# Performance work log

Hardware: AMD Instinct MI355X
Metric: run time of the kernel (lower is better)

## Reference

```python
"""Hybrid bidirectional encoder trunk (DEPTH layers), run on two request groups with shared weights.

Each layer: h = RMSNorm(x); one combined input projection of h is partitioned into three parallel
head groups: (A) a multi-scale centred pooling mixer (4 channel groups, windows 2/4/8/16),
(B) bidirectional grouped-query self-attention with per-head RMS-normalised q/k and 2-D axial rotary
positions on a GRID_W-wide token grid, swept in 128-query blocks, and (C) 4-head cross-attention into
256 memory tokens. Every group has its own SiLU gate path from the same projection. Gated group outputs
are concatenated, passed through one output projection, RMS-normalised (sandwich norm) and added to x.

Inputs:  x_prompt (BATCH, SEQ, D_MODEL), x_sample (DEC_BATCH, DEC_SEQ, D_MODEL),
         mem_prompt (BATCH, 256, D_MODEL), mem_sample (DEC_BATCH, 256, D_MODEL), per-layer stacked weights.
Outputs: (y_prompt (BATCH, SEQ, D_MODEL), y_sample (DEC_BATCH, DEC_SEQ, D_MODEL)).
"""
import jax, jax.numpy as jnp
from jax import lax
import numpy as np

D_MODEL = 1024
BATCH = 16
SEQ = 2048
DEPTH = 2
DEC_BATCH = 4
DEC_SEQ = 4096

GRID_W = 64
N_MEM = 256
HEAD_DIM = 64
N_HEADS = 8
N_KV_HEADS = 2
ATTN_W = N_HEADS * HEAD_DIM
KV_W = N_KV_HEADS * HEAD_DIM
POOL_W = 256
POOL_WINDOWS = (2, 4, 8, 16)
POOL_GROUP = POOL_W // len(POOL_WINDOWS)
N_XHEADS = 4
XATTN_W = N_XHEADS * HEAD_DIM
MIX_W = POOL_W + ATTN_W + XATTN_W
IN_W = 2 * POOL_W + 2 * ATTN_W + 2 * KV_W + 2 * XATTN_W
Q_BLOCK = 128
ROPE_THETA = 10000.0
ROPE_PAIRS = HEAD_DIM // 4
EPS = 1e-6


def rms_norm(x, g):
    xf = x.astype(jnp.float32)
    y = xf * lax.rsqrt(jnp.mean(xf * xf, axis=-1, keepdims=True) + EPS)
    return (y * g.astype(jnp.float32)).astype(x.dtype)


def axial_rope(T):
    rows = T // GRID_W
    row = jnp.repeat(jnp.arange(rows), GRID_W).astype(jnp.float32)
    col = jnp.tile(jnp.arange(GRID_W), rows).astype(jnp.float32)
    freqs = ROPE_THETA ** (-jnp.arange(ROPE_PAIRS, dtype=jnp.float32) / ROPE_PAIRS)
    ang = jnp.stack([row[:, None] * freqs, col[:, None] * freqs], axis=1)
    return jnp.cos(ang), jnp.sin(ang)


def apply_rope(x, cos, sin):
    B, T, H, D = x.shape
    xr = x.astype(jnp.float32).reshape(B, T, H, 2, 2, ROPE_PAIRS)
    a, b = xr[..., 0, :], xr[..., 1, :]
    c, s = cos[None, :, None], sin[None, :, None]
    out = jnp.stack([a * c - b * s, b * c + a * s], axis=-2)
    return out.reshape(B, T, H, D).astype(x.dtype)


def multiscale_pool(u, pool_w, pool_scale):
    B, T, _ = u.shape
    uf = u.astype(jnp.float32)
    cs = jnp.concatenate([jnp.zeros((B, 1, POOL_W), jnp.float32), jnp.cumsum(uf, axis=1)], axis=1)
    t = jnp.arange(T)
    outs = []
    for g, w in enumerate(POOL_WINDOWS):
        lo = jnp.clip(t - w // 2, 0, T)
        hi = jnp.clip(t + w - w // 2, 0, T)
        sl = slice(g * POOL_GROUP, (g + 1) * POOL_GROUP)
        csg = cs[:, :, sl]
        cnt = (hi - lo).astype(jnp.float32)[None, :, None]
        mean = (jnp.take(csg, hi, axis=1) - jnp.take(csg, lo, axis=1)) / cnt
        d = (mean - uf[:, :, sl]).astype(u.dtype)
        outs.append(jnp.einsum('btc,cd->btd', d, pool_w[g]))
    return jnp.concatenate(outs, axis=-1) * pool_scale


def block_self_attention(q, k, v):
    B, T, H, D = q.shape
    G = H // N_KV_HEADS
    nb = T // Q_BLOCK
    qb = q.reshape(B, nb, Q_BLOCK, N_KV_HEADS, G, D).transpose(1, 0, 2, 3, 4, 5)
    scale = D ** -0.5

    def one_block(qblk):
        s = jnp.einsum('bqkgd,bskd->bkgqs', qblk, k, preferred_element_type=jnp.float32) * scale
        p = jax.nn.softmax(s, axis=-1)
        return jnp.einsum('bkgqs,bskd->bqkgd', p.astype(v.dtype), v)

    o = lax.map(one_block, qb)
    return o.transpose(1, 0, 2, 3, 4, 5).reshape(B, T, H * D)


def memory_attention(q, k, v):
    B, T, XH, D = q.shape
    s = jnp.einsum('bthd,bmhd->bhtm', q, k, preferred_element_type=jnp.float32) * (D ** -0.5)
    p = jax.nn.softmax(s, axis=-1)
    return jnp.einsum('bhtm,bmhd->bthd', p.astype(v.dtype), v).reshape(B, T, XH * D)


SPLITS = [int(i) for i in np.cumsum([POOL_W, POOL_W, ATTN_W, KV_W, KV_W, ATTN_W, XATTN_W])]


def hybrid_layer(x, mem, cos, sin, norm_pre, norm_post, w_in, pool_w, pool_scale,
                 q_norm, k_norm, mem_norm, w_mem_kv, w_out):
    B, T, _ = x.shape
    h = rms_norm(x, norm_pre)
    z = jnp.einsum('btd,de->bte', h, w_in)
    u_pool, g_pool, q, k, v, g_attn, q_x, g_x = jnp.split(z, SPLITS, axis=-1)

    pool_out = multiscale_pool(u_pool, pool_w, pool_scale) * jax.nn.silu(g_pool)

    q = apply_rope(rms_norm(q.reshape(B, T, N_HEADS, HEAD_DIM), q_norm), cos, sin)
    k = apply_rope(rms_norm(k.reshape(B, T, N_KV_HEADS, HEAD_DIM), k_norm), cos, sin)
    v = v.reshape(B, T, N_KV_HEADS, HEAD_DIM)
    attn_out = block_self_attention(q, k, v) * jax.nn.silu(g_attn)

    mh = rms_norm(mem, mem_norm)
    kv_m = jnp.einsum('bmd,de->bme', mh, w_mem_kv)
    k_m, v_m = jnp.split(kv_m, [XATTN_W], axis=-1)
    M = mem.shape[1]
    x_out = memory_attention(q_x.reshape(B, T, N_XHEADS, HEAD_DIM),
                             k_m.reshape(B, M, N_XHEADS, HEAD_DIM),
                             v_m.reshape(B, M, N_XHEADS, HEAD_DIM)) * jax.nn.silu(g_x)

    mix = jnp.concatenate([pool_out, attn_out, x_out], axis=-1)
    y = jnp.einsum('bte,ed->btd', mix, w_out)
    return x + rms_norm(y, norm_post)


def run_trunk(x, mem, norm_pre, norm_post, w_in, pool_w, pool_scale,
              q_norm, k_norm, mem_norm, w_mem_kv, w_out):
    cos, sin = axial_rope(x.shape[1])
    for l in range(DEPTH):
        x = hybrid_layer(x, mem, cos, sin, norm_pre[l], norm_post[l], w_in[l], pool_w[l], pool_scale[l],
                         q_norm[l], k_norm[l], mem_norm[l], w_mem_kv[l], w_out[l])
    return x


def setup_inputs(seed: int = 0) -> dict:
    key = jax.random.key(seed)
    ks = jax.random.split(key, 16)
    f32 = jnp.float32

    def gain(k, shape):
        return 1.0 + 0.02 * jax.random.normal(k, shape, f32)

    return {
        "x_prompt": jax.random.normal(ks[0], (BATCH, SEQ, D_MODEL), f32),
        "x_sample": jax.random.normal(ks[1], (DEC_BATCH, DEC_SEQ, D_MODEL), f32),
        "mem_prompt": jax.random.normal(ks[2], (BATCH, N_MEM, D_MODEL), f32),
        "mem_sample": jax.random.normal(ks[3], (DEC_BATCH, N_MEM, D_MODEL), f32),
        "norm_pre": gain(ks[4], (DEPTH, D_MODEL)),
        "norm_post": gain(ks[5], (DEPTH, D_MODEL)),
        "w_in": jax.random.normal(ks[6], (DEPTH, D_MODEL, IN_W), f32) * D_MODEL ** -0.5,
        "pool_w": jax.random.normal(ks[7], (DEPTH, len(POOL_WINDOWS), POOL_GROUP, POOL_GROUP), f32) * POOL_GROUP ** -0.5,
        "pool_scale": 1.0 + 0.1 * jax.random.normal(ks[8], (DEPTH, POOL_W), f32),
        "q_norm": gain(ks[9], (DEPTH, HEAD_DIM)),
        "k_norm": gain(ks[10], (DEPTH, HEAD_DIM)),
        "mem_norm": gain(ks[11], (DEPTH, D_MODEL)),
        "w_mem_kv": jax.random.normal(ks[12], (DEPTH, D_MODEL, 2 * XATTN_W), f32) * D_MODEL ** -0.5,
        "w_out": jax.random.normal(ks[13], (DEPTH, MIX_W, D_MODEL), f32) * MIX_W ** -0.5,
    }


def reference(x_prompt, x_sample, mem_prompt, mem_sample, norm_pre, norm_post, w_in, pool_w, pool_scale,
              q_norm, k_norm, mem_norm, w_mem_kv, w_out):
    y_prompt = run_trunk(x_prompt, mem_prompt, norm_pre, norm_post, w_in, pool_w, pool_scale,
                         q_norm, k_norm, mem_norm, w_mem_kv, w_out)
    y_sample = run_trunk(x_sample, mem_sample, norm_pre, norm_post, w_in, pool_w, pool_scale,
                         q_norm, k_norm, mem_norm, w_mem_kv, w_out)
    return (y_prompt, y_sample)
```

## Files before the change

kernel.hip:

```cpp
#include <hip/hip_runtime.h>
#include <hip/hip_cooperative_groups.h>
#include <stdint.h>
#include <cstdio>
namespace cg = cooperative_groups;

typedef unsigned short bf16_t;
typedef short bf16x8 __attribute__((ext_vector_type(8)));
typedef float f32x4 __attribute__((ext_vector_type(4)));
typedef float f32x16 __attribute__((ext_vector_type(16)));
typedef unsigned u32x4 __attribute__((ext_vector_type(4)));
typedef unsigned u32x2 __attribute__((ext_vector_type(2)));
typedef __bf16 bf16x2_t __attribute__((ext_vector_type(2)));
typedef float f32x2_t __attribute__((ext_vector_type(2)));
#define DI __device__ __forceinline__

constexpr int NTOK = 49152;
constexpr int NPROMPT = 32768;
constexpr int DM = 1024;
constexpr int INW = 2304;
constexpr int NMEMTOK = 5120;
constexpr int DEPTH = 2;
constexpr float EPS = 1e-6f;
constexpr float L2E = 1.4426950408889634f;

// ... 284 lines not shown
                bf16_t* rowp = e.C + (size_t)(tok_w + ai * 128 + m * 16) * 1024 + col_p;
#pragma unroll
                for (int bj = 0; bj < 2; ++bj) {
                    const f32x4 v0 = acc[ai][bj][m][0], v1 = acc[ai][bj][m][1];
                    u32x4 o; o.x = pk_bf16(v0[0], v0[1]); o.y = pk_bf16(v0[2], v0[3]); o.z = pk_bf16(v1[0], v1[1]); o.w = pk_bf16(v1[2], v1[3]);
                    *(u32x4*)(rowp + bj * 128) = o;
                }
            }
    } else if (MODE == 2) {
        if (n0 == 0) {
#pragma unroll
            for (int ai = 0; ai < 2; ++ai)
#pragma unroll
                for (int m = 0; m < 4; ++m) {
                    bf16_t* rowp = e.C + (size_t)(tok_w + ai * 128 + m * 16) * 256 + col_p;
#pragma unroll
                    for (int bj = 0; bj < 2; ++bj) {
                        const f32x4 v0 = acc[ai][bj][m][0], v1 = acc[ai][bj][m][1];
                        u32x4 o; o.x = pk_bf16(v0[0], v0[1]); o.y = pk_bf16(v0[2], v0[3]); o.z = pk_bf16(v1[0], v1[1]); o.w = pk_bf16(v1[2], v1[3]);
                        *(u32x4*)(rowp + bj * 128) = o;
                    }
                }
        } else {
#pragma unroll
            for (int ai = 0; ai < 2; ++ai)
#pragma unroll
                for (int m = 0; m < 4; ++m) {
                    const int mt0 = m0 + wr_e * 64 + ai * 128 + m * 16, b = mt0 >> 8, mm0 = mt0 & 255;
#pragma unroll
                    for (int bj = 0; bj < 2; ++bj) {
                        const int f0 = bj * 128 + wc_e * 32, hx = f0 >> 6, d0 = f0 & 63;
                        store_T16x32(acc[ai][bj][m][0], acc[ai][bj][m][1], smem + 3 * 16384 + 8192 + wave_e * 1024,
                                     e.VT + ((size_t)(b * 4 + hx) * 64 + d0) * 256 + mm0, 256, fr_e, fq_e, tid_e & 63);
                    }
                }
        }
    } else {
        const bool has_qk = (n0 >= 512 && n0 < 1152);
        float* ssx = (float*)(smem + 3 * 16384);
        if (has_qk) {
#pragma unroll
            for (int ai = 0; ai < 2; ++ai)
#pragma unroll
                for (int bj = 0; bj < 2; ++bj)
#pragma unroll
                    for (int m = 0; m < 4; ++m) {
                        float ss = 0.f;
#pragma unroll
                        for (int n = 0; n < 2; ++n)
#pragma unroll
                            for (int j = 0; j < 4; ++j) ss += acc[ai][bj][m][n][j] * acc[ai][bj][m][n][j];
                        ss = x16_add(ss); ss = x32_add(ss);
                        if (fq_e == 0) ssx[((wave_e * 2 + ai) * 2 + bj) * 64 + m * 16 + fr_e] = ss;
                    }
            __syncthreads();
        }
#pragma unroll
        for (int bj = 0; bj < 2; ++bj) {
            const int cb = n0 + bj * 128 + wc_e * 32;
            const int c64 = cb & ~63;
            if (c64 >= 512 && c64 < 1152) {
                const bool isq = c64 < 1024;
                const float* gn = (isq ? e.qn : e.kn) + (wc_e & 1) * 32 + 4 * fq_e;
                const float osc = isq ? 0.125f * L2E : 1.0f;
                const f32x4 g0 = *(const f32x4*)(gn), g1 = *(const f32x4*)(gn + 16);
#pragma unroll
                for (int ai = 0; ai < 2; ++ai)
#pragma unroll
                    for (int m = 0; m < 4; ++m) {
                        const int tok = tok_w + ai * 128 + m * 16;
                        const float ss = ssx[((wave_e * 2 + ai) * 2 + bj) * 64 + m * 16 + fr_e] + ssx[(((wave_e ^ 1) * 2 + ai) * 2 + bj) * 64 + m * 16 + fr_e];
                        const float rinv = rsqrtf(ss * (1.0f / 64.0f) + EPS);
                        const int t = (tok < NPROMPT) ? (tok & 2047) : (tok & 4095);
                        const int ridx = (wc_e & 1) ? (t & 63) : (t >> 6);
                        const f32x4* rt = (const f32x4*)(e.rope + (ridx * 16 + 4 * fq_e) * 2);
                        const f32x4 r01 = rt[0], r23 = rt[1];
                        const float rc[4] = {r01[0], r01[2], r23[0], r23[2]}, rs[4] = {r01[1], r01[3], r23[1], r23[3]};
                        float oa[4], ob[4];
#pragma unroll
                        for (int j = 0; j < 4; ++j) {
                            const float a = acc[ai][bj][m][0][j] * rinv * g0[j], b = acc[ai][bj][m][1][j] * rinv * g1[j];
                            oa[j] = (a * rc[j] - b * rs[j]) * osc; ob[j] = (b * rc[j] + a * rs[j]) * osc;
                        }
                        bf16_t* rowp = e.C + (size_t)tok * INW + cb + 4 * fq_e;
                        u32x2 w0, w1; w0.x = pk_bf16(oa[0], oa[1]); w0.y = pk_bf16(oa[2], oa[3]); w1.x = pk_bf16(ob[0], ob[1]); w1.y = pk_bf16(ob[2], ob[3]);
                        *(u32x2*)(rowp) = w0; *(u32x2*)(rowp + 16) = w1;
                    }
            } else if (c64 >= 1152 && c64 < 1280) {
#pragma unroll
                for (int ai = 0; ai < 2; ++ai)
#pragma unroll
                    for (int m = 0; m < 4; ++m) {
                        const int tok0 = m0 + wr_e * 64 + ai * 128 + m * 16;
                        const int f0 = cb - 1152, kvh = f0 >> 6, d0 = f0 & 63;
                        bf16_t* bp; size_t T;
                        if (tok0 < NPROMPT) { const int b = tok0 >> 11, t = tok0 & 2047; T = 2048; bp = e.VT + ((size_t)(b * 2 + kvh) * 64 + d0) * 2048 + t; }
                        else { const int b = (tok0 - NPROMPT) >> 12, t = tok0 & 4095; T = 4096; bp = e.VT + (size_t)NPROMPT * 128 + ((size_t)(b * 2 + kvh) * 64 + d0) * 4096 + t; }
                        store_T16x32(acc[ai][bj][m][0], acc[ai][bj][m][1], smem + 3 * 16384 + 8192 + wave_e * 1024, bp, T, fr_e, fq_e, tid_e & 63);
                    }
            } else {
                const int kind = (c64 < 256) ? 0 : ((c64 >= 1792 && c64 < 2048) ? 2 : 1);
#pragma unroll
                for (int ai = 0; ai < 2; ++ai)
#pragma unroll
                    for (int m = 0; m < 4; ++m) {
                        bf16_t* rowp = e.C + (size_t)(tok_w + ai * 128 + m * 16) * INW + cb + 8 * fq_e;
                        float v[8];
#pragma unroll
                        for (int n = 0; n < 2; ++n)
#pragma unroll
                            for (int j = 0; j < 4; ++j) { const float x = acc[ai][bj][m][n][j]; v[4 * n + j] = (kind == 0) ? x : ((kind == 2) ? x * (0.125f * L2E) : silu_f(x)); }
                        u32x4 o; o.x = pk_bf16(v[0], v[1]); o.y = pk_bf16(v[2], v[3]); o.z = pk_bf16(v[4], v[5]); o.w = pk_bf16(v[6], v[7]);
                        *(u32x4*)(rowp) = o;
                    }
            }
        }
    }
}

#define SB_() __builtin_amdgcn_sched_barrier(0)
#define KFRAG(KS, KB) (*(const bf16x8*)(kp + (KB) * 4096 + k_off + ((((KS) * 2 + h) ^ kswz) << 4)))
#define VFRAG(KK, DB) (*(const bf16x8*)(vp + (DB) * 4096 + v_off + ((((KK) * 2 + h) ^ vswz) << 4)))
#define EXP4(S, I0) { _Pragma("unroll") for (int i_ = (I0); i_ < (I0) + 4; ++i_) { S[i_] = __builtin_amdgcn_exp2f(S[i_] - mb); rs += S[i_]; } }
#define EXP4F(S, I0) { f32x2_t a_ = {S[(I0)], S[(I0) + 1]}, b_ = {S[(I0) + 2], S[(I0) + 3]}; \
        a_ = a_ - (f32x2_t){mb, mb}; b_ = b_ - (f32x2_t){mb, mb}; \
        S[(I0)] = __builtin_amdgcn_exp2f(a_.x); S[(I0) + 1] = __builtin_amdgcn_exp2f(a_.y); S[(I0) + 2] = __builtin_amdgcn_exp2f(b_.x); S[(I0) + 3] = __builtin_amdgcn_exp2f(b_.y); \
        rs2 += (f32x2_t){S[(I0)], S[(I0) + 1]} + (f32x2_t){S[(I0) + 2], S[(I0) + 3]}; }
#define EXPQ(S, I0) { if (FIXM) EXP4F(S, I0) else EXP4(S, I0) }
#define PACK8(S, I0) ({ u32x4 t_; t_.x = pk_bf16(S[(I0)], S[(I0) + 1]); t_.y = pk_bf16(S[(I0) + 2], S[(I0) + 3]); t_.z = pk_bf16(S[(I0) + 4], S[(I0) + 5]); t_.w = pk_bf16(S[(I0) + 6], S[(I0) + 7]); __builtin_bit_cast(bf16x8, t_); })
DI float max8(const f32x16& s, int i0, float mx) {
    mx = fmaxf(fmaxf(mx, s[i0]), s[i0 + 1]); mx = fmaxf(fmaxf(mx, s[i0 + 2]), s[i0 + 3]);
    mx = fmaxf(fmaxf(mx, s[i0 + 4]), s[i0 + 5]); mx = fmaxf(fmaxf(mx, s[i0 + 6]), s[i0 + 7]);
    return mx;
}
#define EXP2F(S, I0) { S[(I0)] = __builtin_amdgcn_exp2f(S[(I0)]); S[(I0) + 1] = __builtin_amdgcn_exp2f(S[(I0) + 1]); rs += S[(I0)] + S[(I0) + 1]; \
        asm volatile("" : "+v"(S[(I0)]), "+v"(S[(I0) + 1]), "+v"(rs)); }
#define PIN1(X) asm volatile("" : "+v"(X))
template <bool DO_PV, bool DO_QK>
DI void attn_step_fix(f32x16& s0, f32x16& s1, f32x16& n0, f32x16& n1, const bf16x8 (&pp)[4], bf16x8 (&pc)[4],
                      f32x16& o0, f32x16& o1, const float m, float& lsum, const bf16x8 (&qf)[4],
                      const unsigned char* kp, const unsigned char* vp, int k_off, int kswz, int v_off, int vswz, int h) {
    bf16x8 va0, vb0, va1, vb1, va2, vb2, va3, vb3, ka0, kb0, ka1, kb1, ka2, kb2, ka3, kb3;
    float rs = 0.f;
    if (DO_PV) { va0 = VFRAG(0, 0); vb0 = VFRAG(0, 1); va1 = VFRAG(1, 0); vb1 = VFRAG(1, 1); }
    EXP2F(s0, 0);  if (DO_PV) { o0 = mfma32(va0, pp[0], o0); va2 = VFRAG(2, 0); vb2 = VFRAG(2, 1); }
    EXP2F(s0, 2);  if (DO_PV) { o1 = mfma32(vb0, pp[0], o1); va3 = VFRAG(3, 0); vb3 = VFRAG(3, 1); }
    EXP2F(s0, 4);  if (DO_PV) { o0 = mfma32(va1, pp[1], o0); } if (DO_QK) { ka0 = KFRAG(0, 0); kb0 = KFRAG(0, 1); }
    EXP2F(s0, 6);  if (DO_PV) { o1 = mfma32(vb1, pp[1], o1); } if (DO_QK) { ka1 = KFRAG(1, 0); kb1 = KFRAG(1, 1); }
    EXP2F(s0, 8);  if (DO_PV) { o0 = mfma32(va2, pp[2], o0); }
    EXP2F(s0, 10); if (DO_PV) { o1 = mfma32(vb2, pp[2], o1); } pc[0] = PACK8(s0, 0); PIN1(pc[0]);
    EXP2F(s0, 12); if (DO_PV) { o0 = mfma32(va3, pp[3], o0); }
    EXP2F(s0, 14); if (DO_PV) { o1 = mfma32(vb3, pp[3], o1); }
    EXP2F(s1, 0);  if (DO_QK) { n0 = mfma32(ka0, qf[0], (f32x16){0.f, 0.f, 0.f, 0.f, 0.f, 0.f, 0.f, 0.f, 0.f, 0.f, 0.f, 0.f, 0.f, 0.f, 0.f, 0.f}); ka2 = KFRAG(2, 0); kb2 = KFRAG(2, 1); } pc[1] = PACK8(s0, 8); PIN1(pc[1]);
    EXP2F(s1, 2);  if (DO_QK) { n1 = mfma32(kb0, qf[0], (f32x16){0.f, 0.f, 0.f, 0.f, 0.f, 0.f, 0.f, 0.f, 0.f, 0.f, 0.f, 0.f, 0.f, 0.f, 0.f, 0.f}); ka3 = KFRAG(3, 0); kb3 = KFRAG(3, 1); }
    EXP2F(s1, 4);  if (DO_QK) { n0 = mfma32(ka1, qf[1], n0); }
    EXP2F(s1, 6);  if (DO_QK) { n1 = mfma32(kb1, qf[1], n1); }
    EXP2F(s1, 8);  if (DO_QK) { n0 = mfma32(ka2, qf[2], n0); } pc[2] = PACK8(s1, 0); PIN1(pc[2]);
    EXP2F(s1, 10); if (DO_QK) { n1 = mfma32(kb2, qf[2], n1); }
    EXP2F(s1, 12); if (DO_QK) { n0 = mfma32(ka3, qf[3], n0); }
    EXP2F(s1, 14); if (DO_QK) { n1 = mfma32(kb3, qf[3], n1); } pc[3] = PACK8(s1, 8); PIN1(pc[3]);
    lsum += rs;

}
template <bool DO_PV, bool DO_QK, bool FIXM>
DI void attn_step(f32x16& s0, f32x16& s1, f32x16& n0, f32x16& n1, const bf16x8 (&pp)[4], bf16x8 (&pc)[4],
                  f32x16& o0, f32x16& o1, float& m, float& lsum, const bf16x8 (&qf)[4],
                  const unsigned char* kp, const unsigned char* vp, int k_off, int kswz, int v_off, int vswz, int h) {
    if (FIXM) { attn_step_fix<DO_PV, DO_QK>(s0, s1, n0, n1, pp, pc, o0, o1, m, lsum, qf, kp, vp, k_off, kswz, v_off, vswz, h); return; }
    bf16x8 va0, vb0, va1, vb1, va2, vb2, va3, vb3, ka0, kb0, ka1, kb1, ka2, kb2, ka3, kb3;
// ... 109 lines not shown
    lds_barrier();
    *(u32x4*)(smem + 16384 + st_off) = pre.k0; *(u32x4*)(smem + 16384 + 8192 + st_off) = pre.k1;
    *(u32x4*)(smem + st_off) = pre.s0k; *(u32x4*)(smem + 8192 + st_off) = pre.s0v;
    A_LOAD(1);
    lds_barrier();
    {
        const unsigned char* kp = smem + 16384;
        sa0 = mfma32(KFRAG(0, 0), qf[0], (f32x16){0.f, 0.f, 0.f, 0.f, 0.f, 0.f, 0.f, 0.f, 0.f, 0.f, 0.f, 0.f, 0.f, 0.f, 0.f, 0.f});
        sa1 = mfma32(KFRAG(0, 1), qf[0], (f32x16){0.f, 0.f, 0.f, 0.f, 0.f, 0.f, 0.f, 0.f, 0.f, 0.f, 0.f, 0.f, 0.f, 0.f, 0.f, 0.f});
#pragma unroll
        for (int ks = 1; ks < 4; ++ks) { sa0 = mfma32(KFRAG(ks, 0), qf[ks], sa0); sa1 = mfma32(KFRAG(ks, 1), qf[ks], sa1); }
    }
    attn_step<false, true, FIXM>(sa0, sa1, sb0, sb1, pb, pa, o0, o1, m, lsum, qf, smem + 16384 + 8192, smem, k_off, kswz, v_off, vswz, h);
    lds_barrier();
    for (int t = 1; t < nt - 1; t += 2) {
        A_STORE(16384);
        A_LOAD(t + 1);
        SB_();
        attn_step<true, true, FIXM>(sb0, sb1, sa0, sa1, pa, pb, o0, o1, m, lsum, qf, smem, smem + 8192, k_off, kswz, v_off, vswz, h);
        lds_barrier();
        A_STORE(0);
        A_LOAD(t + 2);
        SB_();
        attn_step<true, true, FIXM>(sa0, sa1, sb0, sb1, pb, pa, o0, o1, m, lsum, qf, smem + 16384, smem + 16384 + 8192, k_off, kswz, v_off, vswz, h);
        lds_barrier();
    }
    A_STORE(16384);
    const bf16_t* gp = G + (size_t)(wave * 32 + r) * INW + 8 * h;
    u32x4 gw[4];
#pragma unroll
    for (int pp = 0; pp < 4; ++pp) gw[pp] = *(const u32x4*)(gp + 16 * pp);
    attn_prefetch(pre, nQ, nK, nVT, nldv, tid);
    SB_();
    attn_step<true, false, FIXM>(sb0, sb1, sa0, sa1, pa, pb, o0, o1, m, lsum, qf, smem, smem + 8192, k_off, kswz, v_off, vswz, h);
    lds_barrier();
    {
        const unsigned char* vp = smem + 16384 + 8192;
#pragma unroll
        for (int kk = 0; kk < 4; ++kk) { o0 = mfma32(VFRAG(kk, 0), pb[kk], o0); o1 = mfma32(VFRAG(kk, 1), pb[kk], o1); }
    }
#undef A_LOAD
#undef A_STORE
    const float lt = x32_add(lsum);
    const float inv = 1.0f / lt;
    bf16_t* op = O + (size_t)(wave * 32 + r) * 1024 + 8 * h;
    *(u32x4*)(op) = o_pair_wide(o0, 0, inv, gw[0]);
    *(u32x4*)(op + 16) = o_pair_wide(o0, 2, inv, gw[1]);
    *(u32x4*)(op + 32) = o_pair_wide(o1, 0, inv, gw[2]);
    *(u32x4*)(op + 48) = o_pair_wide(o1, 2, inv, gw[3]);
}

DI void cross_item(const bf16_t* __restrict__ Q, const bf16_t* __restrict__ K, const bf16_t* __restrict__ VT,
                   bf16_t* __restrict__ O, const bf16_t* __restrict__ G, unsigned char* smem) {
    const int tid = opaque_tid(), lane = tid & 63, wave = tid >> 6;
    const int r = lane & 31, h = lane >> 5;
    bf16x8 qf[4];
    {
        const bf16_t* qp = Q + (size_t)(wave * 32 + r) * INW + h * 8;
#pragma unroll
        for (int ks = 0; ks < 4; ++ks) qf[ks] = *(const bf16x8*)(qp + ks * 16);
    }
    const int lrow = tid >> 3, lc = tid & 7;
    const int st_off = lrow * 128 + ((lc ^ ((lrow >> 1) & 7)) << 4);
    {
        u32x4 kk[4], vv[4];
#pragma unroll
        for (int i = 0; i < 4; ++i) { kk[i] = *(const u32x4*)(K + (size_t)(lrow + 64 * i) * 256 + lc * 8); vv[i] = *(const u32x4*)(VT + (size_t)lrow * 256 + (i * 8 + lc) * 8); }
        __syncthreads();
#pragma unroll
        for (int i = 0; i < 4; ++i) { *(u32x4*)(smem + i * 16384 + st_off) = kk[i]; *(u32x4*)(smem + i * 16384 + 8192 + st_off) = vv[i]; }
    }
    const bf16_t* gp = G + (size_t)(wave * 32 + r) * INW + 8 * h;
    u32x4 gw[4];
#pragma unroll
    for (int pp = 0; pp < 4; ++pp) gw[pp] = *(const u32x4*)(gp + 16 * pp);
    __syncthreads();
    const int pr = (r & ~12) | ((r & 4) << 1) | ((r & 8) >> 1);
    const int kswz = (pr >> 1) & 7, vswz = (r >> 1) & 7;
    const int k_off = pr * 128, v_off = r * 128;
    f32x16 o0, o1;
#pragma unroll
    for (int i = 0; i < 16; ++i) { o0[i] = 0.f; o1[i] = 0.f; }
    float m = -1e30f, lsum = 0.f;
#pragma unroll 1
    for (int kt = 0; kt < 4; ++kt) {
        const unsigned char* kp = smem + kt * 16384;
        const unsigned char* vp = kp + 8192;
        f32x16 s0, s1;
        s0 = mfma32(KFRAG(0, 0), qf[0], (f32x16){0.f, 0.f, 0.f, 0.f, 0.f, 0.f, 0.f, 0.f, 0.f, 0.f, 0.f, 0.f, 0.f, 0.f, 0.f, 0.f});
        s1 = mfma32(KFRAG(0, 1), qf[0], (f32x16){0.f, 0.f, 0.f, 0.f, 0.f, 0.f, 0.f, 0.f, 0.f, 0.f, 0.f, 0.f, 0.f, 0.f, 0.f, 0.f});
#pragma unroll
        for (int ks = 1; ks < 4; ++ks) { s0 = mfma32(KFRAG(ks, 0), qf[ks], s0); s1 = mfma32(KFRAG(ks, 1), qf[ks], s1); }
        float mx = s0[0];
        mx = max8(s0, 0, mx); mx = max8(s0, 8, mx); mx = max8(s1, 0, mx); mx = max8(s1, 8, mx);
        mx = xhalf_max(mx);
        const float mnew = fmaxf(m, mx);
        const float alpha = __builtin_amdgcn_exp2f(m - mnew);
        m = mnew;
        const float mb = mnew;
        float rs = 0.f;
#pragma unroll
        for (int i = 0; i < 16; ++i) { s0[i] = __builtin_amdgcn_exp2f(s0[i] - mb); s1[i] = __builtin_amdgcn_exp2f(s1[i] - mb); rs += s0[i] + s1[i]; }
        lsum = lsum * alpha + rs;
#pragma unroll
        for (int i = 0; i < 16; ++i) { o0[i] *= alpha; o1[i] *= alpha; }
        bf16x8 pf[4];
        pf[0] = PACK8(s0, 0); pf[1] = PACK8(s0, 8); pf[2] = PACK8(s1, 0); pf[3] = PACK8(s1, 8);
#pragma unroll
        for (int kk2 = 0; kk2 < 4; ++kk2) { o0 = mfma32(VFRAG(kk2, 0), pf[kk2], o0); o1 = mfma32(VFRAG(kk2, 1), pf[kk2], o1); }
    }
    const float lt = x32_add(lsum);
    const float inv = 1.0f / lt;
    bf16_t* op = O + (size_t)(wave * 32 + r) * 1024 + 8 * h;
    *(u32x4*)(op) = o_pair_wide(o0, 0, inv, gw[0]);
    *(u32x4*)(op + 16) = o_pair_wide(o0, 2, inv, gw[1]);
    *(u32x4*)(op + 32) = o_pair_wide(o1, 0, inv, gw[2]);
    *(u32x4*)(op + 48) = o_pair_wide(o1, 2, inv, gw[3]);
}

DI void pool_item(const bf16_t* __restrict__ Z, const bf16_t* __restrict__ PWT, const float* __restrict__ pscale, bf16_t* __restrict__ MIX,
                  int tokg0, unsigned char* smem) {
    const int tid = opaque_tid(), lane = tid & 63, wave = tid >> 6;
    const int T = (tokg0 < NPROMPT) ? 2048 : 4096;
    const int t0 = tokg0 & (T - 1);
    constexpr int RS = 528;
    const int g = wave & 3, half = 1 << g;
    const int r16 = lane & 15, q4 = lane >> 4;
    const bf16_t* pw = PWT + (size_t)g * 4096 + r16 * 64 + q4 * 8;
    bf16x8 wfr[4][2]; f32x4 psr[4]; u32x2 ggr[2][4];
#pragma unroll
    for (int fi = 0; fi < 4; ++fi) {
        psr[fi] = *(const f32x4*)(pscale + g * 64 + fi * 16 + 4 * q4);
#pragma unroll
        for (int ks = 0; ks < 2; ++ks) wfr[fi][ks] = *(const bf16x8*)(pw + fi * 16 * 64 + ks * 32);
#pragma unroll
        for (int t2 = 0; t2 < 2; ++t2) ggr[t2][fi] = *(const u32x2*)(Z + ((size_t)tokg0 + ((wave >> 2) * 2 + t2) * 16 + r16) * INW + 256 + g * 64 + fi * 16 + 4 * q4);
    }
    __syncthreads();
    for (int id = tid; id < 80 * 32; id += 512) {
        const int rr = id >> 5, c = id & 31;
        const int t = t0 - 8 + rr;
        u32x4 v = (u32x4){0u, 0u, 0u, 0u};
        if (t >= 0 && t < T) v = *(const u32x4*)(Z + (size_t)(tokg0 - 8 + rr) * INW + c * 8);
        *(u32x4*)(smem + rr * RS + c * 16) = v;
    }
    __syncthreads();
    {
        const int th = wave >> 2;
        bf16x8 df[2][2];
#pragma unroll
        for (int t2 = 0; t2 < 2; ++t2)
#pragma unroll
            for (int ks = 0; ks < 2; ++ks) {
                const int tl = (th * 2 + t2) * 16 + r16, t = t0 + tl;
                const int lo = max(t - half, 0), hi = min(t + half, T);
                const float icnt = 1.0f / (float)(hi - lo);
                float s[8];
#pragma unroll
                for (int j = 0; j < 8; ++j) s[j] = 0.f;
                const unsigned char* bp = smem + (tl + 8 - half) * RS + (g * 64 + ks * 32 + q4 * 8) * 2;
                for (int j = 0; j < 2 * half; ++j) {
                    const u32x4 v = *(const u32x4*)(bp + j * RS);
                    s[0] += bflo(v.x); s[1] += bfhi(v.x); s[2] += bflo(v.y); s[3] += bfhi(v.y);
                    s[4] += bflo(v.z); s[5] += bfhi(v.z); s[6] += bflo(v.w); s[7] += bfhi(v.w);
                }
                const u32x4 c = *(const u32x4*)(bp + half * RS);
                u32x4 o;
                o.x = pk_bf16(s[0] * icnt - bflo(c.x), s[1] * icnt - bfhi(c.x));
                o.y = pk_bf16(s[2] * icnt - bflo(c.y), s[3] * icnt - bfhi(c.y));
                o.z = pk_bf16(s[4] * icnt - bflo(c.z), s[5] * icnt - bfhi(c.z));
                o.w = pk_bf16(s[6] * icnt - bflo(c.w), s[7] * icnt - bfhi(c.w));
                df[t2][ks] = __builtin_bit_cast(bf16x8, o);
            }
        f32x4 acc[4][2];
#pragma unroll
        for (int i = 0; i < 4; ++i)
#pragma unroll
            for (int j = 0; j < 2; ++j) acc[i][j] = (f32x4){0.f, 0.f, 0.f, 0.f};
#pragma unroll
        for (int fi = 0; fi < 4; ++fi)
#pragma unroll
            for (int ks = 0; ks < 2; ++ks) {
                const bf16x8 wf = wfr[fi][ks];
#pragma unroll
                for (int t2 = 0; t2 < 2; ++t2) acc[fi][t2] = mfma16(wf, df[t2][ks], acc[fi][t2]);
            }
#pragma unroll
        for (int t2 = 0; t2 < 2; ++t2) {
            const size_t tok = (size_t)tokg0 + (th * 2 + t2) * 16 + r16;
#pragma unroll
            for (int fi = 0; fi < 4; ++fi) {
                const int n = g * 64 + fi * 16 + 4 * q4;
                const f32x4 ps = psr[fi];
                const u32x2 gg = ggr[t2][fi];
                u32x2 w;
                w.x = pk_bf16(acc[fi][t2][0] * ps[0] * bflo(gg.x), acc[fi][t2][1] * ps[1] * bfhi(gg.x));
                w.y = pk_bf16(acc[fi][t2][2] * ps[2] * bflo(gg.y), acc[fi][t2][3] * ps[3] * bfhi(gg.y));
                *(u32x2*)(MIX + tok * 1024 + n) = w;
            }
        }
    }
}

struct PostIn { u32x4 yv[2]; f32x4 xv[4]; };
DI PostIn post_row_load(const float* __restrict__ xsrc, const bf16_t* __restrict__ yh, int lane) {
    PostIn r;
#pragma unroll
    for (int j = 0; j < 2; ++j) r.yv[j] = *(const u32x4*)(yh + j * 512 + lane * 8);
#pragma unroll
    for (int j = 0; j < 2; ++j) { r.xv[2 * j] = *(const f32x4*)(xsrc + j * 512 + lane * 8); r.xv[2 * j + 1] = *(const f32x4*)(xsrc + j * 512 + lane * 8 + 4); }
    return r;
}
DI void post_row_finish(const PostIn& in, bf16_t* __restrict__ yh, const float* __restrict__ gpost, const float* __restrict__ gpre_next,
                        float* __restrict__ xdst, bool last, int lane) {
    u32x4 yv[2]; f32x4 xv[4];
#pragma unroll
    for (int j = 0; j < 2; ++j) yv[j] = in.yv[j];
#pragma unroll
    for (int j = 0; j < 4; ++j) xv[j] = in.xv[j];
    float y[16];
#pragma unroll
    for (int j = 0; j < 2; ++j) {
        y[8 * j + 0] = bflo(yv[j].x); y[8 * j + 1] = bfhi(yv[j].x); y[8 * j + 2] = bflo(yv[j].y); y[8 * j + 3] = bfhi(yv[j].y);
        y[8 * j + 4] = bflo(yv[j].z); y[8 * j + 5] = bfhi(yv[j].z); y[8 * j + 6] = bflo(yv[j].w); y[8 * j + 7] = bfhi(yv[j].w);
    }
    float ss = 0.f;
#pragma unroll
    for (int i = 0; i < 16; ++i) ss += y[i] * y[i];
    ss = wave_sum(ss);
    const float r = rsqrtf(ss * (1.0f / 1024.0f) + EPS);
    float xn[16]; float ss2 = 0.f;
#pragma unroll
    for (int j = 0; j < 2; ++j) {
        const f32x4 g0 = *(const f32x4*)(gpost + j * 512 + lane * 8), g1 = *(const f32x4*)(gpost + j * 512 + lane * 8 + 4);
#pragma unroll
        for (int i = 0; i < 4; ++i) {
            xn[8 * j + i] = xv[2 * j][i] + y[8 * j + i] * r * g0[i];
            xn[8 * j + 4 + i] = xv[2 * j + 1][i] + y[8 * j + 4 + i] * r * g1[i];
        }
    }
#pragma unroll
    for (int i = 0; i < 16; ++i) ss2 += xn[i] * xn[i];
#pragma unroll
    for (int j = 0; j < 2; ++j) {
        *(f32x4*)(xdst + j * 512 + lane * 8) = (f32x4){xn[8 * j], xn[8 * j + 1], xn[8 * j + 2], xn[8 * j + 3]};
        *(f32x4*)(xdst + j * 512 + lane * 8 + 4) = (f32x4){xn[8 * j + 4], xn[8 * j + 5], xn[8 * j + 6], xn[8 * j + 7]};
    }
    if (!last) {
        ss2 = wave_sum(ss2);
        const float r2 = rsqrtf(ss2 * (1.0f / 1024.0f) + EPS);
#pragma unroll
        for (int j = 0; j < 2; ++j) {
            const f32x4 g0 = *(const f32x4*)(gpre_next + j * 512 + lane * 8), g1 = *(const f32x4*)(gpre_next + j * 512 + lane * 8 + 4);
            u32x4 o;
            o.x = pk_bf16(xn[8 * j] * r2 * g0[0], xn[8 * j + 1] * r2 * g0[1]);
            o.y = pk_bf16(xn[8 * j + 2] * r2 * g0[2], xn[8 * j + 3] * r2 * g0[3]);
            o.z = pk_bf16(xn[8 * j + 4] * r2 * g1[0], xn[8 * j + 5] * r2 * g1[1]);
            o.w = pk_bf16(xn[8 * j + 6] * r2 * g1[2], xn[8 * j + 7] * r2 * g1[3]);
            *(u32x4*)(yh + j * 512 + lane * 8) = o;
        }
    }
}

#define XB_TMO      128
#define XB_XCNT(j)  (256  + 64 * (j))
#define XB_XSUB(j)  (1280 + 64 * (j))
#define XB_XGEN(j)  (2304 + 64 * (j))
#define XB_TOP      3328
#define XB_TOPGEN   3392
#define XCD_BAR_WORDS 3456
#define XB_SPIN_CAP (1u << 18)
#define LAS __attribute__((address_space(3)))
DI unsigned xb_ld(unsigned* p)              { return __hip_atomic_load(p, __ATOMIC_RELAXED, __HIP_MEMORY_SCOPE_AGENT); }
DI unsigned xb_add(unsigned* p, unsigned v) { return __hip_atomic_fetch_add(p, v, __ATOMIC_RELAXED, __HIP_MEMORY_SCOPE_AGENT); }
DI unsigned xb_xcc_id() { return (unsigned)__builtin_amdgcn_s_getreg((3 << 11) | 20) & 0xFu; }
#define XB_SPIN(cond, bar) do { unsigned _sp = 0; while (cond) { __builtin_amdgcn_s_sleep(1); \
    if ((++_sp & 255u) == 0u) { if (xb_ld(&(bar)[XB_TMO])) break; if (_sp > XB_SPIN_CAP) { atomicAdd(&(bar)[XB_TMO], 1u); break; } } } } while (0)
struct XcdBarrier { unsigned* bar; unsigned x; volatile LAS unsigned* st; };
DI XcdBarrier xcd_barrier_post(unsigned* bar, volatile LAS unsigned* st) {
    XcdBarrier b; b.bar = bar; b.x = xb_xcc_id(); b.st = st;
    if (threadIdx.x == 0) (void)xb_add(&bar[XB_XCNT(b.x)], 1u);
// ... 81 lines not shown
                constexpr int NR = NTOK + 2 * NMEMTOK;
                auto desc = [&](int i, const float*& src, const float*& g, bf16_t*& dst) {
                    if (i < NTOK) { src = (i < NPROMPT) ? p.x_prompt + (size_t)i * DM : p.x_sample + (size_t)(i - NPROMPT) * DM; g = p.norm_pre; dst = H + (size_t)i * DM; }
                    else { const int ii = i - NTOK, l = ii / NMEMTOK, mt = ii % NMEMTOK;
                           src = (mt < 4096) ? p.mem_prompt + (size_t)mt * DM : p.mem_sample + (size_t)(mt - 4096) * DM; g = p.mem_norm + l * DM; dst = MH + ((size_t)l * NMEMTOK + mt) * DM; }
                };
                int i = bid * 8 + wave;
                if (i < NR) {
                    const float *s, *g; bf16_t* d; desc(i, s, g, d);
                    RowIn cur = rms_row_load(s, lane);
                    for (; i < NR; i += nb * 8) {
                        const int in = (i + nb * 8 < NR) ? i + nb * 8 : NR - 1;
                        const float *s2, *g2; bf16_t* d2; desc(in, s2, g2, d2);
                        const RowIn nxt = rms_row_load(s2, lane);
                        rms_row_finish(cur, g, d, lane);
                        cur = nxt; g = g2; d = d2;
                    }
                }
            }
            { const int tid = opaque_tid(); for (int i = bid * 512 + tid; i < 1024; i += nb * 512) rope_entry(i, ROPE); }
        } else {
            const int l = (ph - 1) >> 2, sub = (ph - 1) & 3;
            if (sub == 0) {
                EpiArgs e; e.C = Z; e.VT = VT; e.qn = p.q_norm + l * 64; e.kn = p.k_norm + l * 64; e.rope = ROPE;
                const bf16_t* Wl = WIN + (size_t)l * INW * DM;
                EpiArgs e2; e2.C = KM + (size_t)l * NMEMTOK * 256; e2.VT = VMT + (size_t)l * NMEMTOK * 256; e2.qn = nullptr; e2.kn = nullptr; e2.rope = nullptr;
                const bf16_t* Wm = WMEM + (size_t)l * 512 * DM;
                const bf16_t* Am = MH + (size_t)l * NMEMTOK * DM;
                auto tile1 = [&](int i, const bf16_t*& ta, const bf16_t*& tb, int& tm0, int& tn0) {
                    if (i < 1728) {
                        const int j = i >> 3, mg = j / 72, rem = j % 72;
                        tm0 = ((i & 7) * 24 + mg * 8 + (rem & 7)) * 256; tn0 = (rem >> 3) * 256; ta = H; tb = Wl;
                    } else { const int j = i - 1728; tm0 = (j >> 1) * 256; tn0 = (j & 1) * 256; ta = Am; tb = Wm; }
                };
                bool pre = false;
                for (int i = bid; i < 1728 + 40; i += nb) {
                    const bf16_t *ta, *tb, *na = nullptr, *nbp = nullptr; int tm0, tn0, xm = 0, xn = 0;
                    tile1(i, ta, tb, tm0, tn0);
                    if (i + nb < 1728 + 40) tile1(i + nb, na, nbp, xm, xn);
                    const bool nperm = (i + nb < 1728) ? !(xn >= 512 && xn < 1152) : (xn == 0);
                    if (i < 1728) gemm_tile<0>(ta, tb, tm0, tn0, e, smem, pre, na, nbp, xm, xn, nperm);
                    else gemm_tile<2>(ta, tb, tm0, tn0, e2, smem, pre, na, nbp, xm, xn, nperm);
                    pre = (na != nullptr);
                }
            } else if (sub == 1) {
                const int lane = opaque_tid() & 63;
                float gq = fabsf(p.q_norm[l * 64 + lane]), gk = fabsf(p.k_norm[l * 64 + lane]);
                gq = wave_max(gq); gk = wave_max(gk);
                const float mfix = 8.0f * gq * gk * 1.02f * L2E;
                const bool fixm = mfix < 28.0f;
                {
                    auto sdec = [&](int i, const bf16_t*& q, const bf16_t*& k, const bf16_t*& vt, int& T, bf16_t*& o, const bf16_t*& g) {
                        int b, kvh, j; size_t tok0, vtb;
                        if (i < 512) { const int R = i >> 8, ip = i & 255, grp = ip & 7; j = R * 32 + (ip >> 3); b = grp >> 1; kvh = grp & 1; T = 4096;
                            tok0 = (size_t)NPROMPT + (size_t)b * 4096; vtb = (size_t)NPROMPT * 128 + ((size_t)(b * 2 + kvh) * 64) * 4096; }
                        else { const int ii = i - 512, R = ii >> 8, ip = ii & 255, grp = R * 8 + (ip & 7); j = ip >> 3; b = grp >> 1; kvh = grp & 1; T = 2048;
                            tok0 = (size_t)b * 2048; vtb = ((size_t)(b * 2 + kvh) * 64) * 2048; }
                        const int qblk = j >> 2, head = kvh * 4 + (j & 3);
                        const size_t q0 = tok0 + (size_t)qblk * 256;
                        q = Z + q0 * INW + 512 + head * 64; k = Z + tok0 * INW + 1024 + kvh * 64; vt = VT + vtb;
                        o = MIX + q0 * 1024 + 256 + head * 64; g = Z + q0 * INW + 1280 + head * 64;
                    };
                    if (bid < 1536) {
                        AttnPre pre;
                        { const bf16_t *q, *k, *vt, *g; bf16_t* o; int T; sdec(bid, q, k, vt, T, o, g); attn_prefetch(pre, q, k, vt, T, opaque_tid()); }
                        __builtin_amdgcn_s_waitcnt(0x0F70);
                        for (int i = bid; i < 1536; i += nb) {
                            const bf16_t *q, *k, *vt, *g, *nq, *nk, *nvt, *ng; bf16_t *o, *no; int T, nT;
                            sdec(i, q, k, vt, T, o, g);
                            sdec((i + nb < 1536) ? i + nb : i, nq, nk, nvt, nT, no, ng);
                            if (fixm) attn_item<true>(q, INW, k, INW, vt, T, T, o, g, smem, mfix, pre, nq, nk, nvt, nT);
                            else attn_item<false>(q, INW, k, INW, vt, T, T, o, g, smem, 0.f, pre, nq, nk, nvt, nT);
                        }
                    }
                }
                for (int i = bid; i < 768; i += nb) {
                    const int qb = i >> 2, hx = i & 3;
                    const size_t q0 = (size_t)qb * 256;
                    const int b = (q0 < NPROMPT) ? (int)(q0 >> 11) : 16 + (int)((q0 - NPROMPT) >> 12);
                    cross_item(Z + q0 * INW + 1792 + hx * 64, KM + ((size_t)l * NMEMTOK + (size_t)b * 256) * 256 + hx * 64,
                               VMT + (size_t)l * NMEMTOK * 256 + ((size_t)(b * 4 + hx) * 64) * 256,
                               MIX + q0 * 1024 + 768 + hx * 64, Z + q0 * INW + 2048 + hx * 64, smem);
                }
                for (int i = bid; i < 768; i += nb) pool_item(Z, PW + (size_t)l * 4 * 4096, p.pool_scale + l * 256, MIX, i * 64, smem);
            } else if (sub == 2) {
                EpiArgs e; e.C = H; e.VT = nullptr; e.qn = nullptr; e.kn = nullptr; e.rope = nullptr;
                const bf16_t* Wl = WOUT + (size_t)l * DM * DM;
                auto tile2 = [&](int i, int& tm0, int& tn0) {
                    const int j = i >> 3, mg = j >> 5, rem = j & 31;
                    tm0 = ((i & 7) * 24 + mg * 8 + (rem & 7)) * 256; tn0 = (rem >> 3) * 256;
                };
                bool pre = false;
                for (int i = bid; i < 768; i += nb) {
                    int tm0, tn0, xm = 0, xn = 0; tile2(i, tm0, tn0);
                    const bool more = (i + nb < 768);
                    if (more) tile2(i + nb, xm, xn);
                    gemm_tile<1>(MIX, Wl, tm0, tn0, e, smem, pre, more ? MIX : nullptr, Wl, xm, xn, true);
                    pre = more;
                }
            } else {
                const bool last = (l == DEPTH - 1);
                auto xsrc = [&](int i) -> const float* {
                    return (l == 0) ? ((i < NPROMPT) ? p.x_prompt + (size_t)i * DM : p.x_sample + (size_t)(i - NPROMPT) * DM) : p.out + (size_t)i * DM; };
                const int tid = opaque_tid(), lane = tid & 63, wave = tid >> 6;
                int i = bid * 8 + wave;
                if (i < NTOK) {
                    PostIn cur = post_row_load(xsrc(i), H + (size_t)i * DM, lane);
                    for (; i < NTOK; i += nb * 8) {
                        const int in = (i + nb * 8 < NTOK) ? i + nb * 8 : i;
                        const PostIn nxt = post_row_load(xsrc(in), H + (size_t)in * DM, lane);
                        post_row_finish(cur, H + (size_t)i * DM, p.norm_post + l * DM, p.norm_pre + (last ? l : l + 1) * DM, p.out + (size_t)i * DM, last, lane);
                        cur = nxt;
                    }
                }
            }
        }
        if (ph + 1 < p.phase_end) xcd_barrier(xb);
    }
}

extern "C" void kernel_launch(void* const* d_in, const int* in_sizes, int n_in, void* d_out, int out_size, void* d_ws, size_t ws_size,
                              hipStream_t stream) {
    static int grid_blocks = 0;
    if (!grid_blocks) {
        int dev = 0, cus = 0, per_cu = 0;
        hipGetDevice(&dev);
        hipDeviceGetAttribute(&cus, hipDeviceAttributeMultiprocessorCount, dev);
        hipOccupancyMaxActiveBlocksPerMultiprocessor(&per_cu, fwd_megakernel, 512, 0);
        if (per_cu > 1) per_cu = 1;
        if (per_cu < 1) per_cu = 1;
        grid_blocks = cus * per_cu;
    }
    Params p{};
    p.x_prompt = (const float*)d_in[0]; p.x_sample = (const float*)d_in[1]; p.mem_prompt = (const float*)d_in[2]; p.mem_sample = (const float*)d_in[3];
    p.norm_pre = (const float*)d_in[4]; p.norm_post = (const float*)d_in[5]; p.w_in = (const float*)d_in[6]; p.pool_w = (const float*)d_in[7];
    p.pool_scale = (const float*)d_in[8]; p.q_norm = (const float*)d_in[9]; p.k_norm = (const float*)d_in[10]; p.mem_norm = (const float*)d_in[11];
    p.w_mem_kv = (const float*)d_in[12]; p.w_out = (const float*)d_in[13];
    p.out = (float*)d_out; p.ws = (unsigned char*)d_ws;
    p.phase_begin = 0; p.phase_end = 1 + 4 * DEPTH;
    if (ws_size < WS_TOTAL) { fprintf(stderr, "workspace too small: %zu < %zu\n", ws_size, (size_t)WS_TOTAL); return; }
    hipMemsetAsync((unsigned char*)d_ws + OFF_BAR, 0, BAR_BYTES, stream);
    void* args[] = {&p};
    hipError_t e = hipLaunchCooperativeKernel((void*)fwd_megakernel, dim3(grid_blocks), dim3(512), args, 0, stream);
    if (e != hipSuccess) fprintf(stderr, "cooperative launch failed: %s (grid %d)\n", hipGetErrorString(e), grid_blocks);
}
```

Measured before the change: 1.651 ms.

## Widen rope epilogue stores, unroll attention kv loop, pipeline pool phase

In the q/k rope epilogue, a permlane16 swap between lane pairs lets each lane issue one 16-byte store instead of two 8-byte stores. The attention key-tile loop is now fully unrolled. The pooling mixer becomes a persistent phase: weights and scales load once per block, the next tile's Z rows and gates are prefetched into registers while the current tile is computed, and the window size is a template parameter so the inner sum loop fully unrolls. The weight row order is permuted so gate loads and MIX stores become 16 bytes wide. The costs are higher register pressure and reliance on the permlane16_swap builtin being available on this target.

```diff
diff --git a/kernel.hip b/kernel.hip
--- a/kernel.hip
+++ b/kernel.hip
@@ -390,9 +390,11 @@
                             const float a = acc[ai][bj][m][0][j] * rinv * g0[j], b = acc[ai][bj][m][1][j] * rinv * g1[j];
                             oa[j] = (a * rc[j] - b * rs[j]) * osc; ob[j] = (b * rc[j] + a * rs[j]) * osc;
                         }
-                        bf16_t* rowp = e.C + (size_t)tok * INW + cb + 4 * fq_e;
-                        u32x2 w0, w1; w0.x = pk_bf16(oa[0], oa[1]); w0.y = pk_bf16(oa[2], oa[3]); w1.x = pk_bf16(ob[0], ob[1]); w1.y = pk_bf16(ob[2], ob[3]);
-                        *(u32x2*)(rowp) = w0; *(u32x2*)(rowp + 16) = w1;
+                        unsigned ax = pk_bf16(oa[0], oa[1]), ay = pk_bf16(oa[2], oa[3]), bx = pk_bf16(ob[0], ob[1]), by = pk_bf16(ob[2], ob[3]);
+                        { auto r_ = __builtin_amdgcn_permlane16_swap(ax, bx, false, false); ax = r_[0]; bx = r_[1]; }
+                        { auto r_ = __builtin_amdgcn_permlane16_swap(ay, by, false, false); ay = r_[0]; by = r_[1]; }
+                        bf16_t* rowp = e.C + (size_t)tok * INW + cb + 4 * fq_e + ((fq_e & 1) ? 12 : 0);
+                        *(u32x4*)(rowp) = (u32x4){ax, ay, bx, by};
                     }
             } else if (c64 >= 1152 && c64 < 1280) {
 #pragma unroll
@@ -668,7 +670,7 @@
 #pragma unroll
     for (int i = 0; i < 16; ++i) { o0[i] = 0.f; o1[i] = 0.f; }
     float m = -1e30f, lsum = 0.f;
-#pragma unroll 1
+#pragma unroll
     for (int kt = 0; kt < 4; ++kt) {
         const unsigned char* kp = smem + kt * 16384;
         const unsigned char* vp = kp + 8192;
@@ -704,85 +706,109 @@
     *(u32x4*)(op + 48) = o_pair_wide(o1, 2, inv, gw[3]);
 }
 
-DI void pool_item(const bf16_t* __restrict__ Z, const bf16_t* __restrict__ PWT, const float* __restrict__ pscale, bf16_t* __restrict__ MIX,
-                  int tokg0, unsigned char* smem) {
-    const int tid = opaque_tid(), lane = tid & 63, wave = tid >> 6;
-    const int T = (tokg0 < NPROMPT) ? 2048 : 4096;
-    const int t0 = tokg0 & (T - 1);
+template <int HALF>
+DI void pool_window(bf16x8 (&df)[2][2], const unsigned char* smem, int th, int r16, int q4, int g, int t0, int T) {
     constexpr int RS = 528;
-    const int g = wave & 3, half = 1 << g;
-    const int r16 = lane & 15, q4 = lane >> 4;
-    const bf16_t* pw = PWT + (size_t)g * 4096 + r16 * 64 + q4 * 8;
-    bf16x8 wfr[4][2]; f32x4 psr[4]; u32x2 ggr[2][4];
-#pragma unroll
-    for (int fi = 0; fi < 4; ++fi) {
-        psr[fi] = *(const f32x4*)(pscale + g * 64 + fi * 16 + 4 * q4);
-#pragma unroll
-        for (int ks = 0; ks < 2; ++ks) wfr[fi][ks] = *(const bf16x8*)(pw + fi * 16 * 64 + ks * 32);
-#pragma unroll
-        for (int t2 = 0; t2 < 2; ++t2) ggr[t2][fi] = *(const u32x2*)(Z + ((size_t)tokg0 + ((wave >> 2) * 2 + t2) * 16 + r16) * INW + 256 + g * 64 + fi * 16 + 4 * q4);
-    }
-    __syncthreads();
-    for (int id = tid; id < 80 * 32; id += 512) {
-        const int rr = id >> 5, c = id & 31;
-        const int t = t0 - 8 + rr;
+#pragma unroll
+    for (int t2 = 0; t2 < 2; ++t2)
+#pragma unroll
+        for (int ks = 0; ks < 2; ++ks) {
+            const int tl = (th * 2 + t2) * 16 + r16, t = t0 + tl;
+            const int lo = max(t - HALF, 0), hi = min(t + HALF, T);
+            const float icnt = 1.0f / (float)(hi - lo);
+            float s[8];
+#pragma unroll
+            for (int j = 0; j < 8; ++j) s[j] = 0.f;
+            const unsigned char* bp = smem + (tl + 8 - HALF) * RS + (g * 64 + ks * 32 + q4 * 8) * 2;
+#pragma unroll
+            for (int j = 0; j < 2 * HALF; ++j) {
+                const u32x4 v = *(const u32x4*)(bp + j * RS);
+                s[0] += bflo(v.x); s[1] += bfhi(v.x); s[2] += bflo(v.y); s[3] += bfhi(v.y);
+                s[4] += bflo(v.z); s[5] += bfhi(v.z); s[6] += bflo(v.w); s[7] += bfhi(v.w);
+            }
+            const u32x4 c = *(const u32x4*)(bp + HALF * RS);
+            u32x4 o;
+            o.x = pk_bf16(s[0] * icnt - bflo(c.x), s[1] * icnt - bfhi(c.x));
+            o.y = pk_bf16(s[2] * icnt - bflo(c.y), s[3] * icnt - bfhi(c.y));
+            o.z = pk_bf16(s[4] * icnt - bflo(c.z), s[5] * icnt - bfhi(c.z));
+            o.w = pk_bf16(s[6] * icnt - bflo(c.w), s[7] * icnt - bfhi(c.w));
+            df[t2][ks] = __builtin_bit_cast(bf16x8, o);
+        }
+}
+
+struct PoolPre { u32x4 u[5]; u32x4 gg[2][2]; };
+DI void pool_prefetch(PoolPre& pp, const bf16_t* __restrict__ Z, int tokg0, int tid) {
+    const int lane = tid & 63, wave = tid >> 6, g = wave & 3, th = wave >> 2, r16 = lane & 15, q4 = lane >> 4;
+    const int T = (tokg0 < NPROMPT) ? 2048 : 4096, t0 = tokg0 & (T - 1);
+#pragma unroll
+    for (int k = 0; k < 5; ++k) {
+        const int id = tid + 512 * k, rr = id >> 5, c = id & 31, t = t0 - 8 + rr;
         u32x4 v = (u32x4){0u, 0u, 0u, 0u};
         if (t >= 0 && t < T) v = *(const u32x4*)(Z + (size_t)(tokg0 - 8 + rr) * INW + c * 8);
-        *(u32x4*)(smem + rr * RS + c * 16) = v;
-    }
-    __syncthreads();
-    {
-        const int th = wave >> 2;
+        pp.u[k] = v;
+    }
+#pragma unroll
+    for (int t2 = 0; t2 < 2; ++t2)
+#pragma unroll
+        for (int pr = 0; pr < 2; ++pr)
+            pp.gg[t2][pr] = *(const u32x4*)(Z + ((size_t)tokg0 + (th * 2 + t2) * 16 + r16) * INW + 256 + g * 64 + pr * 32 + 8 * q4);
+}
+DI void pool_phase(const bf16_t* __restrict__ Z, const bf16_t* __restrict__ PWT, const float* __restrict__ pscale, bf16_t* __restrict__ MIX,
+                   int bid, int nb, unsigned char* smem) {
+    if (bid >= 768) return;
+    const int tid = opaque_tid(), lane = tid & 63, wave = tid >> 6;
+    constexpr int RS = 528;
+    const int g = wave & 3, th = wave >> 2, r16 = lane & 15, q4 = lane >> 4;
+    bf16x8 wfr[4][2]; f32x4 psr[4];
+#pragma unroll
+    for (int fi = 0; fi < 4; ++fi) {
+        const int nrow = 32 * (fi >> 1) + 8 * (r16 >> 2) + 4 * (fi & 1) + (r16 & 3);
+#pragma unroll
+        for (int ks = 0; ks < 2; ++ks) wfr[fi][ks] = *(const bf16x8*)(PWT + (size_t)g * 4096 + nrow * 64 + ks * 32 + q4 * 8);
+        psr[fi] = *(const f32x4*)(pscale + g * 64 + 32 * (fi >> 1) + 8 * q4 + 4 * (fi & 1));
+    }
+    PoolPre pp;
+    pool_prefetch(pp, Z, bid * 64, tid);
+    for (int i = bid; i < 768; i += nb) {
+        const int tokg0 = i * 64;
+        const int T = (tokg0 < NPROMPT) ? 2048 : 4096, t0 = tokg0 & (T - 1);
+        lds_barrier();
+#pragma unroll
+        for (int k = 0; k < 5; ++k) { const int id = tid + 512 * k, rr = id >> 5, c = id & 31; *(u32x4*)(smem + rr * RS + c * 16) = pp.u[k]; }
+        u32x4 gcur[2][2];
+#pragma unroll
+        for (int t2 = 0; t2 < 2; ++t2) { gcur[t2][0] = pp.gg[t2][0]; gcur[t2][1] = pp.gg[t2][1]; }
+        pool_prefetch(pp, Z, ((i + nb < 768) ? i + nb : i) * 64, tid);
+        lds_barrier();
         bf16x8 df[2][2];
-#pragma unroll
-        for (int t2 = 0; t2 < 2; ++t2)
-#pragma unroll
-            for (int ks = 0; ks < 2; ++ks) {
-                const int tl = (th * 2 + t2) * 16 + r16, t = t0 + tl;
-                const int lo = max(t - half, 0), hi = min(t + half, T);
-                const float icnt = 1.0f / (float)(hi - lo);
-                float s[8];
-#pragma unroll
-                for (int j = 0; j < 8; ++j) s[j] = 0.f;
-                const unsigned char* bp = smem + (tl + 8 - half) * RS + (g * 64 + ks * 32 + q4 * 8) * 2;
-                for (int j = 0; j < 2 * half; ++j) {
-                    const u32x4 v = *(const u32x4*)(bp + j * RS);
-                    s[0] += bflo(v.x); s[1] += bfhi(v.x); s[2] += bflo(v.y); s[3] += bfhi(v.y);
-                    s[4] += bflo(v.z); s[5] += bfhi(v.z); s[6] += bflo(v.w); s[7] += bfhi(v.w);
-                }
-                const u32x4 c = *(const u32x4*)(bp + half * RS);
-                u32x4 o;
-                o.x = pk_bf16(s[0] * icnt - bflo(c.x), s[1] * icnt - bfhi(c.x));
-                o.y = pk_bf16(s[2] * icnt - bflo(c.y), s[3] * icnt - bfhi(c.y));
-                o.z = pk_bf16(s[4] * icnt - bflo(c.z), s[5] * icnt - bfhi(c.z));
-                o.w = pk_bf16(s[6] * icnt - bflo(c.w), s[7] * icnt - bfhi(c.w));
-                df[t2][ks] = __builtin_bit_cast(bf16x8, o);
-            }
+        switch (g) {
+            case 0: pool_window<1>(df, smem, th, r16, q4, g, t0, T); break;
+            case 1: pool_window<2>(df, smem, th, r16, q4, g, t0, T); break;
+            case 2: pool_window<4>(df, smem, th, r16, q4, g, t0, T); break;
+            default: pool_window<8>(df, smem, th, r16, q4, g, t0, T); break;
+        }
         f32x4 acc[4][2];
 #pragma unroll
-        for (int i = 0; i < 4; ++i)
-#pragma unroll
-            for (int j = 0; j < 2; ++j) acc[i][j] = (f32x4){0.f, 0.f, 0.f, 0.f};
+        for (int a = 0; a < 4; ++a)
+#pragma unroll
+            for (int j = 0; j < 2; ++j) acc[a][j] = (f32x4){0.f, 0.f, 0.f, 0.f};
 #pragma unroll
         for (int fi = 0; fi < 4; ++fi)
 #pragma unroll
-            for (int ks = 0; ks < 2; ++ks) {
-                const bf16x8 wf = wfr[fi][ks];
-#pragma unroll
-                for (int t2 = 0; t2 < 2; ++t2) acc[fi][t2] = mfma16(wf, df[t2][ks], acc[fi][t2]);
-            }
+            for (int ks = 0; ks < 2; ++ks)
+#pragma unroll
+                for (int t2 = 0; t2 < 2; ++t2) acc[fi][t2] = mfma16(wfr[fi][ks], df[t2][ks], acc[fi][t2]);
 #pragma unroll
         for (int t2 = 0; t2 < 2; ++t2) {
             const size_t tok = (size_t)tokg0 + (th * 2 + t2) * 16 + r16;
 #pragma unroll
-            for (int fi = 0; fi < 4; ++fi) {
-                const int n = g * 64 + fi * 16 + 4 * q4;
-                const f32x4 ps = psr[fi];
-                const u32x2 gg = ggr[t2][fi];
-                u32x2 w;
-                w.x = pk_bf16(acc[fi][t2][0] * ps[0] * bflo(gg.x), acc[fi][t2][1] * ps[1] * bfhi(gg.x));
-                w.y = pk_bf16(acc[fi][t2][2] * ps[2] * bflo(gg.y), acc[fi][t2][3] * ps[3] * bfhi(gg.y));
-                *(u32x2*)(MIX + tok * 1024 + n) = w;
+            for (int pr = 0; pr < 2; ++pr) {
+                const u32x4 gg = gcur[t2][pr];
+                const f32x4 a = acc[2 * pr][t2], b = acc[2 * pr + 1][t2], pa = psr[2 * pr], pb = psr[2 * pr + 1];
+                u32x4 w;
+                w.x = pk_bf16(a[0] * pa[0] * bflo(gg.x), a[1] * pa[1] * bfhi(gg.x)); w.y = pk_bf16(a[2] * pa[2] * bflo(gg.y), a[3] * pa[3] * bfhi(gg.y));
+                w.z = pk_bf16(b[0] * pb[0] * bflo(gg.z), b[1] * pb[1] * bfhi(gg.z)); w.w = pk_bf16(b[2] * pb[2] * bflo(gg.w), b[3] * pb[3] * bfhi(gg.w));
+                *(u32x4*)(MIX + tok * 1024 + g * 64 + pr * 32 + 8 * q4) = w;
             }
         }
     }
@@ -1030,7 +1056,7 @@
                                VMT + (size_t)l * NMEMTOK * 256 + ((size_t)(b * 4 + hx) * 64) * 256,
                                MIX + q0 * 1024 + 768 + hx * 64, Z + q0 * INW + 2048 + hx * 64, smem);
                 }
-                for (int i = bid; i < 768; i += nb) pool_item(Z, PW + (size_t)l * 4 * 4096, p.pool_scale + l * 256, MIX, i * 64, smem);
+                pool_phase(Z, PW + (size_t)l * 4 * 4096, p.pool_scale + l * 256, MIX, bid, nb, smem);
             } else if (sub == 2) {
                 EpiArgs e; e.C = H; e.VT = nullptr; e.qn = nullptr; e.kn = nullptr; e.rope = nullptr;
                 const bf16_t* Wl = WOUT + (size_t)l * DM * DM;
```

Measured after the change: 1.608 ms. -2.6%, faster.
